# Performance work log

Hardware: AMD Instinct MI355X
Metric: run time of the kernel (lower is better)

## Reference

```python
"""Hybrid Fourier / gated-linear-attention diffusion backbone: one inference step.

Trunk of DEPTH interleaved layers. Layer l runs three sub-layers:
  half-step SwiGLU FFN (residual weight 1/2)
  -> token mixer (l mod 2): 0 = FNet-style Fourier mixing over 4 channel groups,
     1 = bidirectional chunked GLA (gated linear attention, low-rank decay gates)
  -> half-step SwiGLU FFN (residual weight 1/2).
Every sub-layer: x + w * gate * RMSNorm_post(f(RMSNorm_pre(x) * (1 + scale) + shift)),
with (shift, scale, gate) per sub-layer from SiLU(cond) @ ada_w[l] + ada_b[l].
Context tokens use cond = c_ctx and see only context; latent tokens use cond = c.
The Fourier mixer treats context and latent as separate sequences; the GLA latent
scans (forward and backward) start from the final context scan state of their direction.
Latent q/k of GLA get axial 2-D rotary positions (row = t // GRID_W, col = t % GRID_W);
context carries no position.

Inputs:
  x_prompt  (BATCH, SEQ, D_MODEL)          context tokens of new requests
  x_sample  (DEC_BATCH, DEC_SEQ, D_MODEL)  noisy latent grid tokens
  state_gla (DEC_BATCH, N_GLA_LAYERS, 2, GLA_HEADS, HEAD_K, HEAD_V) cached final context
            scan states of every GLA layer (axis 2: 0 = forward, 1 = backward direction)
  c         (DEC_BATCH, D_MODEL) conditioning of the latent requests
  c_ctx     (D_MODEL,) learned context modulation vector
  weights (see setup_inputs)
Outputs (tuple):
  y_prompt      (BATCH, SEQ, D_MODEL)
  y_sample      (DEC_BATCH, DEC_SEQ, D_MODEL)
  new_state_gla (BATCH, N_GLA_LAYERS, 2, GLA_HEADS, HEAD_K, HEAD_V)
"""
import jax, jax.numpy as jnp
from jax import lax

D_MODEL = 2048
BATCH = 16
SEQ = 256
DEPTH = 2
DEC_BATCH = 2
DEC_SEQ = 1024

GRID_W = 64
N_MIXERS = 2
N_FOURIER_LAYERS = (DEPTH + 1) // 2
N_GLA_LAYERS = DEPTH // 2
N_MOD = 9
D_FF = 5632
FOURIER_GROUPS = 4
FOURIER_GROUP_W = D_MODEL // FOURIER_GROUPS
GLA_HEADS = 4
DK_TOT = D_MODEL // 2
DV_TOT = D_MODEL
HEAD_K = DK_TOT // GLA_HEADS
HEAD_V = DV_TOT // GLA_HEADS
GATE_RANK = 16
GATE_TAU = 16.0
CHUNK = 64
ROPE_PAIRS = HEAD_K // 4
ROPE_BASE = 10000.0
EPS = 1e-6
GLA_IN_COLS = 4 * DK_TOT + 2 * DV_TOT + 2 * GATE_RANK
GLA_SPLITS = [DK_TOT, 2 * DK_TOT, 3 * DK_TOT, 4 * DK_TOT, 4 * DK_TOT + DV_TOT,
              4 * DK_TOT + 2 * DV_TOT, 4 * DK_TOT + 2 * DV_TOT + GATE_RANK]


def rms_norm(x, g):
    xf = x.astype(jnp.float32)
    y = xf * lax.rsqrt(jnp.mean(xf * xf, axis=-1, keepdims=True) + EPS)
    return (y * g.astype(jnp.float32)).astype(x.dtype)


def modulation(cond, w, b):
    m = jax.nn.silu(cond) @ w + b
    return m.reshape(cond.shape[0], N_MOD, D_MODEL)


def pre_mod(x, g, m, k):
    return rms_norm(x, g) * (1 + m[:, 3 * k + 1, None, :]) + m[:, 3 * k, None, :]


def post_add(x, out, g, m, k, w):
    return x + w * m[:, 3 * k + 2, None, :] * rms_norm(out, g)


def swiglu(h, w_gu, w_down):
    gate, up = jnp.split(h @ w_gu, 2, axis=-1)
    return (jax.nn.silu(gate) * up) @ w_down


def fourier_mix(h, w):
    B, T, _ = h.shape
    hg = h.astype(jnp.float32).reshape(B, T, FOURIER_GROUPS, FOURIER_GROUP_W)
    f = jnp.fft.fft2(hg, axes=(1, 3), norm='ortho').real
    return f.reshape(B, T, D_MODEL).astype(h.dtype) @ w


def axial_rope(rows):
    row = jnp.repeat(jnp.arange(rows), GRID_W).astype(jnp.float32)
    col = jnp.tile(jnp.arange(GRID_W), rows).astype(jnp.float32)
    inv = ROPE_BASE ** (-jnp.arange(ROPE_PAIRS, dtype=jnp.float32) / ROPE_PAIRS)
    ang = jnp.concatenate([row[:, None] * inv, col[:, None] * inv], axis=-1)
    return jnp.cos(ang), jnp.sin(ang)


def apply_rope(x, rope):
    cos, sin = rope
    c = cos[None, :, None, :]
    s = sin[None, :, None, :]
    xr = x.astype(jnp.float32).reshape(x.shape[:-1] + (HEAD_K // 2, 2))
    xe, xo = xr[..., 0], xr[..., 1]
    out = jnp.stack([xe * c - xo * s, xe * s + xo * c], axis=-1)
    return out.reshape(x.shape).astype(x.dtype)


def gla_scan(q, k, v, g, s0):
    B, T, H, _ = q.shape
    n = T // CHUNK

    def chunks(a):
        return a.astype(jnp.float32).reshape(B, n, CHUNK, H, a.shape[-1]).transpose(1, 0, 3, 2, 4)

    causal = jnp.tril(jnp.ones((CHUNK, CHUNK), dtype=bool))[:, :, None]

    def step(S, inp):
        qc, kc, vc, gc = inp
        b = jnp.cumsum(gc, axis=2)
        o_inter = jnp.einsum('bhik,bhkv->bhiv', qc * jnp.exp(b), S)
        diff = b[:, :, :, None, :] - b[:, :, None, :, :]
        decay = jnp.exp(jnp.where(causal, diff, -jnp.inf))
        scores = jnp.einsum('bhik,bhjk,bhijk->bhij', qc, kc, decay)
        o = o_inter + jnp.einsum('bhij,bhjv->bhiv', scores, vc)
        b_last = b[:, :, -1:, :]
        S = jnp.exp(b_last[:, :, 0, :, None]) * S + jnp.einsum(
            'bhjk,bhjv->bhkv', kc * jnp.exp(b_last - b), vc)
        return S, o

    S, o = lax.scan(step, s0.astype(jnp.float32), (chunks(q), chunks(k), chunks(v), chunks(g)))
    o = o.transpose(1, 0, 3, 2, 4).reshape(B, T, H, v.shape[-1])
    return o.astype(v.dtype), S.astype(v.dtype)


def gla_mix(h, w_in, wg_up, b_g, g_norm, w_out, s0, rope):
    B, T, _ = h.shape
    qf, kf, qb, kb, v, r, lr_f, lr_b = jnp.split(h @ w_in, GLA_SPLITS, axis=-1)

    def heads(a):
        return a.reshape(B, T, GLA_HEADS, -1)

    qf, kf, qb, kb, v, r = (heads(a) for a in (qf, kf, qb, kb, v, r))
    if rope is not None:
        qf, kf, qb, kb = (apply_rope(a, rope) for a in (qf, kf, qb, kb))

    def log_decay(lr, d):
        return heads(jax.nn.log_sigmoid((lr @ wg_up[d] + b_g[d]).astype(jnp.float32)) / GATE_TAU)

    scale = HEAD_K ** -0.5
    o_f, s_f = gla_scan(qf * scale, kf, v, log_decay(lr_f, 0), s0[:, 0])

    def flip(a):
        return jnp.flip(a, axis=1)

    o_b, s_b = gla_scan(flip(qb) * scale, flip(kb), flip(v), flip(log_decay(lr_b, 1)), s0[:, 1])
    o = rms_norm(o_f + flip(o_b), g_norm) * jax.nn.silu(r)
    return o.reshape(B, T, DV_TOT) @ w_out, jnp.stack([s_f, s_b], axis=1)


def trunk(x, cond, gla_init, rope, ada_w, ada_b, norm_pre, norm_post, ffn_w_gate_up,
          ffn_w_down, fourier_w, gla_w_in, gla_w_gate_up, gla_b_gate, gla_norm, gla_w_out):
    B = x.shape[0]
    states = []
    for l in range(DEPTH):
        m = modulation(cond, ada_w[l], ada_b[l])
        h = pre_mod(x, norm_pre[l, 0], m, 0)
        x = post_add(x, swiglu(h, ffn_w_gate_up[l, 0], ffn_w_down[l, 0]), norm_post[l, 0], m, 0, 0.5)
        h = pre_mod(x, norm_pre[l, 1], m, 1)
        j = l // N_MIXERS
        if l % N_MIXERS == 0:
            out = fourier_mix(h, fourier_w[j])
        else:
            if gla_init is None:
                s0 = jnp.zeros((B, 2, GLA_HEADS, HEAD_K, HEAD_V), x.dtype)
            else:
                s0 = gla_init[:, j]
            out, st = gla_mix(h, gla_w_in[j], gla_w_gate_up[j], gla_b_gate[j], gla_norm[j],
                              gla_w_out[j], s0, rope)
            states.append(st)
        x = post_add(x, out, norm_post[l, 1], m, 1, 1.0)
        h = pre_mod(x, norm_pre[l, 2], m, 2)
        x = post_add(x, swiglu(h, ffn_w_gate_up[l, 1], ffn_w_down[l, 1]), norm_post[l, 2], m, 2, 0.5)
    return x, states


def setup_inputs(seed: int = 0) -> dict:
    key = jax.random.key(seed)
    ks = jax.random.split(key, 17)
    f32 = jnp.float32
    nrm = lambda k, s, sc: jax.random.normal(k, s, f32) * sc
    return {
        'x_prompt': nrm(ks[0], (BATCH, SEQ, D_MODEL), 1.0),
        'x_sample': nrm(ks[1], (DEC_BATCH, DEC_SEQ, D_MODEL), 1.0),
        'state_gla': nrm(ks[2], (DEC_BATCH, N_GLA_LAYERS, 2, GLA_HEADS, HEAD_K, HEAD_V), 0.5),
        'c': nrm(ks[3], (DEC_BATCH, D_MODEL), 1.0),
        'c_ctx': nrm(ks[4], (D_MODEL,), 1.0),
        'ada_w': nrm(ks[5], (DEPTH, D_MODEL, N_MOD * D_MODEL), 0.5 * D_MODEL ** -0.5),
        'ada_b': nrm(ks[6], (DEPTH, N_MOD * D_MODEL), 0.02),
        'norm_pre': 1.0 + nrm(ks[7], (DEPTH, 3, D_MODEL), 0.02),
        'norm_post': 1.0 + nrm(ks[8], (DEPTH, 3, D_MODEL), 0.02),
        'ffn_w_gate_up': nrm(ks[9], (DEPTH, 2, D_MODEL, 2 * D_FF), D_MODEL ** -0.5),
        'ffn_w_down': nrm(ks[10], (DEPTH, 2, D_FF, D_MODEL), D_FF ** -0.5),
        'fourier_w': nrm(ks[11], (N_FOURIER_LAYERS, D_MODEL, D_MODEL), D_MODEL ** -0.5),
        'gla_w_in': nrm(ks[12], (N_GLA_LAYERS, D_MODEL, GLA_IN_COLS), D_MODEL ** -0.5),
        'gla_w_gate_up': nrm(ks[13], (N_GLA_LAYERS, 2, GATE_RANK, DK_TOT), GATE_RANK ** -0.5),
        'gla_b_gate': nrm(ks[14], (N_GLA_LAYERS, 2, DK_TOT), 0.1),
        'gla_norm': 1.0 + nrm(ks[15], (N_GLA_LAYERS, HEAD_V), 0.02),
        'gla_w_out': nrm(ks[16], (N_GLA_LAYERS, DV_TOT, D_MODEL), DV_TOT ** -0.5),
    }


def reference(x_prompt, x_sample, state_gla, c, c_ctx, ada_w, ada_b, norm_pre, norm_post,
              ffn_w_gate_up, ffn_w_down, fourier_w, gla_w_in, gla_w_gate_up, gla_b_gate,
              gla_norm, gla_w_out):
    y_prompt, ctx_states = trunk(x_prompt, c_ctx[None, :], None, None, ada_w, ada_b, norm_pre,
                                 norm_post, ffn_w_gate_up, ffn_w_down, fourier_w, gla_w_in,
                                 gla_w_gate_up, gla_b_gate, gla_norm, gla_w_out)
    new_state_gla = jnp.stack(ctx_states, axis=1)
    rows = x_sample.shape[1] // GRID_W
    rope = axial_rope(rows)
    y_sample, _ = trunk(x_sample, c, state_gla, rope, ada_w, ada_b, norm_pre, norm_post,
                        ffn_w_gate_up, ffn_w_down, fourier_w, gla_w_in, gla_w_gate_up,
                        gla_b_gate, gla_norm, gla_w_out)
    return (y_prompt, y_sample, new_state_gla)
```

## Files before the change

kernel.hip:

```cpp
#include <hip/hip_runtime.h>
#include <hip/hip_cooperative_groups.h>
#include <cstdio>
#include <cstdint>
namespace cg = cooperative_groups;

#define LAS __attribute__((address_space(3)))
typedef unsigned short bf16_t;
typedef short bf16x8 __attribute__((ext_vector_type(8)));
typedef float f32x4 __attribute__((ext_vector_type(4)));
typedef float f32x2 __attribute__((ext_vector_type(2)));
typedef unsigned u32x4 __attribute__((ext_vector_type(4)));
typedef unsigned u32x2 __attribute__((ext_vector_type(2)));

constexpr int D = 2048, FF = 5632, NCTX = 4096, MROWS = 6144, NMOD = 9 * D;
constexpr int PLD = 6400;
constexpr float EPS = 1e-6f;
constexpr int LDS_BYTES = 157696 + 64, LDS_BARST = 157696;

constexpr size_t MiB = 1u << 20;
constexpr size_t WS_PTRTAB = 32768;
constexpr size_t WS_MOD = 1 * MiB, WS_SQ = 2 * MiB, WS_EL = 3 * MiB, WS_FCT = 4 * MiB, WS_CTC = 5 * MiB, WS_CTL = 6 * MiB;
constexpr size_t WS_LR = 11 * MiB;
constexpr size_t WS_COMB = 12 * MiB;
constexpr size_t WS_W1 = 16 * MiB, WS_W2 = 192 * MiB, WS_FW = 280 * MiB, WS_WO = 288 * MiB, WS_WA = 296 * MiB, WS_WV = 322 * MiB;
// ... 531 lines not shown
    unsigned* cnt = (unsigned*)(F.ws + WS_PCNT + (size_t)(slot * 32 + pm) * 256);
    asm volatile("s_waitcnt vmcnt(0)" ::: "memory");
    __syncthreads();
    if (F.tid == 0) {
        __hip_atomic_fetch_add(cnt, 1u, __ATOMIC_RELAXED, __HIP_MEMORY_SCOPE_AGENT);
        unsigned sp = 0;
        while (__hip_atomic_load(cnt, __ATOMIC_RELAXED, __HIP_MEMORY_SCOPE_AGENT) < 8u) { __builtin_amdgcn_s_sleep(1); if (++sp > (1u << 22)) break; }
        __builtin_amdgcn_fence(__ATOMIC_ACQUIRE, "agent");
        asm volatile("s_waitcnt vmcnt(0)" ::: "memory");
    }
    __syncthreads();
    const int lp = (s - 1) / 3, kp = (s - 1) % 3, l = s / 3, k = s % 3;
#pragma unroll
    for (int q = 0; q < 3; ++q) { const int r = rbase + q;
        const int cidx = r < NCTX ? 0 : 1 + ((r - NCTX) >> 10);
        const f32x4* Gp = (const f32x4*)(COMB + (size_t)(((lp * 3 + cidx) * 3 + kp) * 3 + 0) * D);
        const f32x4* Ap = (const f32x4*)(COMB + (size_t)(((l * 3 + cidx) * 3 + k) * 3 + 1) * D);
        const f32x4* Bp = (const f32x4*)(COMB + (size_t)(((l * 3 + cidx) * 3 + k) * 3 + 2) * D);
        const u32x2* o4 = (const u32x2*)(OUTB + (size_t)r * D);
        f32x4 g[8], a[8], b[8]; u32x2 ov[8];
        const float part = lane < 32 ? __hip_atomic_load(SQ + (size_t)r * 32 + lane, __ATOMIC_RELAXED, __HIP_MEMORY_SCOPE_AGENT) : 0.f;
#pragma unroll
        for (int j = 0; j < 8; ++j) { ov[j] = o4[lane + 64 * j]; g[j] = Gp[lane + 64 * j]; }
        if (s < 6) {
#pragma unroll
            for (int j = 0; j < 8; ++j) { a[j] = Ap[lane + 64 * j]; b[j] = Bp[lane + 64 * j]; }
        }
        const float rs = rsqrtf(wave_sum(part) * (1.0f / D) + EPS);
#pragma unroll
        for (int j = 0; j < 8; ++j) {
            const f32x4 o = {__uint_as_float(ov[j].x << 16), __uint_as_float(ov[j].x & 0xffff0000u), __uint_as_float(ov[j].y << 16), __uint_as_float(ov[j].y & 0xffff0000u)};
            x[q][j] += g[j] * (o * rs); }
#pragma unroll
        for (int j = 0; j < 8; ++j) ((f32x4*)(F.out + (size_t)r * D))[lane + 64 * j] = x[q][j];
        if (s == 4 && lane < 32) WSP(float, WS_LR)[(size_t)r * 32 + lane] = 0.f;
        if (s < 6) {
            float ss = 0.f;
#pragma unroll
            for (int j = 0; j < 8; ++j) ss += (x[q][j][0] * x[q][j][0] + x[q][j][1] * x[q][j][1]) + (x[q][j][2] * x[q][j][2] + x[q][j][3] * x[q][j][3]);
            const float rr = rsqrtf(wave_sum(ss) * (1.0f / D) + EPS);
            u32x2* hb = (u32x2*)(HB + (size_t)r * D);
#pragma unroll
            for (int j = 0; j < 8; ++j) { const f32x4 h = x[q][j] * rr * a[j] + b[j]; u32x2 o; o.x = cvt_pk_bf16(h[0], h[1]); o.y = cvt_pk_bf16(h[2], h[3]); hb[lane + 64 * j] = o; }
        }
    }
}

__device__ __forceinline__ void g2_phase(Frame& F) {
    LAS float* Gs = (LAS float*)F.lds;
    LAS float* Tot = (LAS float*)(F.lds + 65536);
    LAS float* LRs = (LAS float*)(F.lds + 65536 + 2048);
    LAS bf16_t* KHs = (LAS bf16_t*)(F.lds + 65536 + 2048 + 4096);
    const int tid = F.tid, ch = tid & 255, th = __builtin_amdgcn_readfirstlane(tid >> 8);
    const bf16_t* P = WSP(bf16_t, WS_P); bf16_t* QT = WSP(bf16_t, WS_QT); bf16_t* KT = WSP(bf16_t, WS_KT); bf16_t* KHT = WSP(bf16_t, WS_KHT); float* EL = WSP(float, WS_EL);
    for (int it = blockIdx.x; it < 768; it += gridDim.x) {
        const int cgk = it >> 3, d = (it >> 2) & 1, h = it & 3;
        int b, c, row0, lat;
        if (cgk < 64) { b = cgk >> 2; c = cgk & 3; row0 = b * 256 + c * 64; lat = 0; } else { const int cl = cgk - 64; b = cl >> 4; c = cl & 15; row0 = NCTX + b * 1024 + c * 64; lat = 1; }
        const int chd = h * 256 + ch;
        for (int e = tid; e < 1024; e += 512) { const int i = e >> 4, rk = e & 15; LRs[e] = WSP(float, WS_LR)[(size_t)(row0 + i) * 32 + d * 16 + rk]; }
        float wg[16];
#pragma unroll
        for (int rk = 0; rk < 16; ++rk) wg[rk] = F.ggu[(size_t)(d * 16 + rk) * 1024 + chd];
        const float bg = F.gbg[d * 1024 + chd];
        __syncthreads();
        float run = 0.f;
        for (int ii = 0; ii < 32; ++ii) {
            const int i = d == 0 ? th * 32 + ii : th * 32 + 31 - ii;
            float xg = bg;
#pragma unroll
            for (int q4 = 0; q4 < 4; ++q4) { const f32x4 l4 = *(const LAS f32x4*)(LRs + i * 16 + q4 * 4);
                xg += l4[0] * wg[q4 * 4] + l4[1] * wg[q4 * 4 + 1] + l4[2] * wg[q4 * 4 + 2] + l4[3] * wg[q4 * 4 + 3]; }
            const float g = (fminf(xg, 0.f) - __logf(1.0f + __expf(-fabsf(xg)))) * 0.0625f;
            run += g; Gs[i * 256 + ch] = run;
        }
        Tot[th * 256 + ch] = run;
        __syncthreads();
        const float tot0 = Tot[ch], tot1 = Tot[256 + ch], total = tot0 + tot1;
        const float fix = (d == 0) ? (th == 1 ? tot0 : 0.f) : (th == 0 ? tot1 : 0.f);
        const int p = ch >> 1;
        const float inv = exp2f(-(float)(p & 63) * (13.287712379549449f / 64.0f));
        const int qcol = (d ? 2048 : 0) + chd, kcol = (d ? 3072 : 1024) + chd;
        const float elc = __expf(total);
        bf16_t qraw[32], kraw[32];
#pragma unroll
        for (int ii = 0; ii < 32; ++ii) { const size_t row = (size_t)(row0 + th * 32 + ii); qraw[ii] = P[row * PLD + qcol]; kraw[ii] = P[row * PLD + kcol]; }
#pragma unroll
        for (int ii = 0; ii < 32; ++ii) {
            const int i = th * 32 + ii; const size_t row = (size_t)(row0 + i);
            const float bb = Gs[i * 256 + ch] + fix;
            float qv = bf2f(qraw[ii]), kv = bf2f(kraw[ii]);
            if (lat) {
                const float ang = (float)(p < 64 ? c : i) * inv; const float sn = __sinf(ang), cs = __cosf(ang);
                const float qo = __shfl_xor(qv, 1), ko = __shfl_xor(kv, 1);
                if (ch & 1) { qv = qo * sn + qv * cs; kv = ko * sn + kv * cs; } else { qv = qv * cs - qo * sn; kv = kv * cs - ko * sn; }
            }
            const float qt = qv * 0.0625f * __expf(bb), kt = kv * __expf(-bb), kh = kt * elc;
            QT[((size_t)d * MROWS + row) * 1024 + chd] = (bf16_t)(cvt_pk_bf16(qt, 0.f) & 0xffffu);
            KT[((size_t)d * MROWS + row) * 1024 + chd] = (bf16_t)(cvt_pk_bf16(kt, 0.f) & 0xffffu);
            KHs[ch * 72 + i] = (bf16_t)(cvt_pk_bf16(kh, 0.f) & 0xffffu);
        }
        if (th == 0) EL[(size_t)(d * 96 + cgk) * 1024 + chd] = elc;
        __syncthreads();
        { const int rch = tid >> 1, hf = tid & 1;
          bf16_t* dst = (lat ? KHT + (size_t)2 * 16 * 1024 * 256 + ((size_t)((d * 2 + b) * 1024 + h * 256 + rch)) * 1024 : KHT + ((size_t)((d * 16 + b) * 1024 + h * 256 + rch)) * 256) + c * 64 + hf * 32;
          const LAS u32x4* src = (const LAS u32x4*)(KHs + rch * 72 + hf * 32);
#pragma unroll
          for (int j = 0; j < 4; ++j) ((u32x4*)dst)[j] = src[j]; }
        __syncthreads();
    }
}

constexpr int SC_QS = 0, SC_KS = 33792, SC_STS = 67584, SC_KHS = 101376, SC_VS = 138240, SC_PS = 147456, SC_ELS = 156672;
__device__ __forceinline__ int scan_item(int c, int G, int k) {
    if (G == 256) { const int x = c & 7, y = c >> 3, vs = y & 7;
        if (y < 16) { if (k == 0) return ((x + 8 * (y >> 3)) << 3) | vs; if (k < 3) return 128 + (((x + 8 * ((y >> 3) * 2 + (k - 1))) << 3) | vs); return -1; }
        return k < 6 ? 128 + (((32 + x + 8 * (((y - 16) >> 3) * 6 + k)) << 3) | vs) : -1; }
    const int id = k * G + c; return id < 1152 ? id : -1;
}
__device__ __forceinline__ void scan_phase(Frame& F) {
    const int tid = F.tid, lane = F.lane, w = F.wave, fr = lane & 15, fq = lane >> 4;
    LAS unsigned char* lds = F.lds;
    const bf16_t* QT = WSP(bf16_t, WS_QT); const bf16_t* KT = WSP(bf16_t, WS_KT); const bf16_t* KHT = WSP(bf16_t, WS_KHT); const bf16_t* VT = WSP(bf16_t, WS_VT);
    const float* EL = WSP(float, WS_EL); bf16_t* O = WSP(bf16_t, WS_O);
    for (int kk_ = 0;; ++kk_) {
        const int id = scan_item(blockIdx.x, gridDim.x, kk_); if (id < 0) break;
        const int lat = id < 128, ii = lat ? id : id - 128, vs = ii & 7, d = (ii >> 3) & 1, h = (ii >> 4) & 3, b = ii >> 6;
        const int T = lat ? 1024 : 256, nch = T >> 6, rowb = lat ? NCTX + b * 1024 : b * 256;
        const bf16_t* Qp = QT + ((size_t)d * MROWS + rowb) * 1024 + h * 256;
        const bf16_t* Kp = KT + ((size_t)d * MROWS + rowb) * 1024 + h * 256;
        const bf16_t* KHp = lat ? KHT + (size_t)2 * 16 * 1024 * 256 + ((size_t)((d * 2 + b) * 1024 + h * 256)) * 1024 : KHT + ((size_t)((d * 16 + b) * 1024 + h * 256)) * 256;
        const bf16_t* Vp = lat ? VT + (size_t)16 * 2048 * 256 + ((size_t)(b * 2048 + h * 512 + vs * 64)) * 1024 : VT + ((size_t)(b * 2048 + h * 512 + vs * 64)) * 256;
        const float* ELp = EL + (size_t)(d * 96 + (lat ? 64 + b * 16 : b * 4)) * 1024 + h * 256;
        bf16_t* Op = O + ((size_t)d * MROWS + rowb) * D + h * 512 + vs * 64;
        f32x4 acc[2][4];
        float zz = 0.f; asm volatile("" : "+v"(zz));
        if (lat) { const float* S0 = F.state + ((size_t)((b * 2 + d) * 4 + h)) * 256 * 512 + vs * 64;
            int sb = (w * 32 + 4 * fq) * 512 + fr; asm volatile("" : "+v"(sb));
#pragma unroll
            for (int ct = 0; ct < 2; ++ct)
#pragma unroll
                for (int vt = 0; vt < 4; ++vt)
#pragma unroll
                    for (int jj = 0; jj < 4; ++jj) acc[ct][vt][jj] = S0[sb + (ct * 16 + jj) * 512 + vt * 16]; }
        else {
#pragma unroll
            for (int ct = 0; ct < 2; ++ct)
#pragma unroll
                for (int vt = 0; vt < 4; ++vt) acc[ct][vt] = (f32x4){zz, zz, zz, zz}; }
#define SC_WRITE_STS() do { _Pragma("unroll") for (int ct = 0; ct < 2; ++ct) _Pragma("unroll") for (int vt = 0; vt < 4; ++vt) { u32x2 o_; o_.x = cvt_pk_bf16(acc[ct][vt][0], acc[ct][vt][1]); o_.y = cvt_pk_bf16(acc[ct][vt][2], acc[ct][vt][3]); \
            *(LAS u32x2*)(lds + SC_STS + (vt * 16 + fr) * 528 + (w * 32 + ct * 16 + 4 * fq) * 2) = o_; } } while (0)
        SC_WRITE_STS();
        u32x4 pq[4], pk[4], ph[4], pv; f32x4 pe = {zz, zz, zz, zz};
#define SC_LOAD(cc) do { const int c_ = (cc); \
            _Pragma("unroll") for (int q = 0; q < 4; ++q) { const int e = tid + 512 * q, row = e >> 5, ck = e & 31; \
                pq[q] = *(const u32x4*)(Qp + (size_t)(c_ * 64 + row) * 1024 + ck * 8); pk[q] = *(const u32x4*)(Kp + (size_t)(c_ * 64 + row) * 1024 + ck * 8); } \
            _Pragma("unroll") for (int q = 0; q < 4; ++q) { const int e = tid + 512 * q, row = e >> 3, ck = e & 7; ph[q] = *(const u32x4*)(KHp + (size_t)row * T + c_ * 64 + ck * 8); } \
            { const int row = tid >> 3, ck = tid & 7; pv = *(const u32x4*)(Vp + (size_t)row * T + c_ * 64 + ck * 8); } \
            if (tid < 64) pe = *(const f32x4*)(ELp + (size_t)c_ * 1024 + tid * 4); } while (0)
#define SC_STORE() do { \
            _Pragma("unroll") for (int q = 0; q < 4; ++q) { const int e = tid + 512 * q, row = e >> 5, ck = e & 31; \
                *(LAS u32x4*)(lds + SC_QS + row * 528 + ck * 16) = pq[q]; *(LAS u32x4*)(lds + SC_KS + row * 528 + ck * 16) = pk[q]; } \
            _Pragma("unroll") for (int q = 0; q < 4; ++q) { const int e = tid + 512 * q, row = e >> 3, ck = e & 7; *(LAS u32x4*)(lds + SC_KHS + row * 144 + ck * 16) = ph[q]; } \
            { const int row = tid >> 3, ck = tid & 7; *(LAS u32x4*)(lds + SC_VS + row * 144 + ck * 16) = pv; } \
            if (tid < 64) *(LAS f32x4*)(lds + SC_ELS + tid * 16) = pe; } while (0)
        SC_LOAD(d == 0 ? 0 : nch - 1);
        const int itile = w >> 1, t2 = (w & 1) * 2;
        for (int s = 0; s < nch; ++s) {
            const int c = d == 0 ? s : nch - 1 - s;
            SC_STORE();
            __syncthreads();
            if (s + 1 < nch) SC_LOAD(d == 0 ? s + 1 : nch - 2 - s);
#define SC_LD8(dst, off) do { _Pragma("unroll") for (int kk = 0; kk < 8; ++kk) dst[kk] = *(const LAS bf16x8*)(lds + (off) + kk * 64); } while (0)
#define SC_MM8(accv, af, bf_) do { f32x4 acc2_ = {zz, zz, zz, zz}; _Pragma("unroll") for (int kk = 0; kk < 4; ++kk) { accv = __builtin_amdgcn_mfma_f32_16x16x32_bf16(af[kk], bf_[kk], accv, 0, 0, 0); \
        acc2_ = __builtin_amdgcn_mfma_f32_16x16x32_bf16(af[kk + 4], bf_[kk + 4], acc2_, 0, 0, 0); } accv += acc2_; } while (0)
#define SC_KEEP8(x) asm volatile("" :: "v"(x[0]), "v"(x[1]), "v"(x[2]), "v"(x[3]), "v"(x[4]), "v"(x[5]), "v"(x[6]), "v"(x[7]))
            bf16x8 qf[8], fa[8];
            const int qoff = SC_QS + (itile * 16 + fr) * 528 + fq * 16;
            const int jt0 = t2, jt1 = t2 + 1;
            const bool live0 = d == 0 ? (jt0 <= itile) : (jt0 >= itile), live1 = d == 0 ? (jt1 <= itile) : (jt1 >= itile);
            f32x4 sc0 = {zz, zz, zz, zz}, sc1 = {zz, zz, zz, zz};
            f32x4 oa[2]; oa[0] = (f32x4){zz, zz, zz, zz}; oa[1] = (f32x4){zz, zz, zz, zz};
            SC_LD8(qf, qoff);
            if (live0) { SC_LD8(fa, SC_KS + (jt0 * 16 + fr) * 528 + fq * 16); __builtin_amdgcn_sched_barrier(0); SC_MM8(sc0, fa, qf); SC_KEEP8(fa); __builtin_amdgcn_sched_barrier(0); }
            if (live1) { SC_LD8(fa, SC_KS + (jt1 * 16 + fr) * 528 + fq * 16); __builtin_amdgcn_sched_barrier(0); SC_MM8(sc1, fa, qf); SC_KEEP8(fa); __builtin_amdgcn_sched_barrier(0); }
            SC_LD8(fa, SC_STS + ((t2 + 0) * 16 + fr) * 528 + fq * 16); __builtin_amdgcn_sched_barrier(0); SC_MM8(oa[0], fa, qf); SC_KEEP8(fa); __builtin_amdgcn_sched_barrier(0);
            SC_LD8(fa, SC_STS + ((t2 + 1) * 16 + fr) * 528 + fq * 16); __builtin_amdgcn_sched_barrier(0); SC_MM8(oa[1], fa, qf); SC_KEEP8(fa); SC_KEEP8(qf); __builtin_amdgcn_sched_barrier(0);
            { const int iabs = itile * 16 + fr;
#pragma unroll
              for (int jj = 0; jj < 4; ++jj) { const int j0 = jt0 * 16 + 4 * fq + jj, j1 = jt1 * 16 + 4 * fq + jj;
                  const bool ok0 = live0 && (d == 0 ? (j0 <= iabs) : (j0 >= iabs)), ok1 = live1 && (d == 0 ? (j1 <= iabs) : (j1 >= iabs));
                  sc0[jj] = ok0 ? sc0[jj] : 0.f; sc1[jj] = ok1 ? sc1[jj] : 0.f; }
              u32x2 o0, o1; o0.x = cvt_pk_bf16(sc0[0], sc0[1]); o0.y = cvt_pk_bf16(sc0[2], sc0[3]); o1.x = cvt_pk_bf16(sc1[0], sc1[1]); o1.y = cvt_pk_bf16(sc1[2], sc1[3]);
              *(LAS u32x2*)(lds + SC_PS + (itile * 16 + fr) * 144 + (jt0 * 16 + 4 * fq) * 2) = o0;
              *(LAS u32x2*)(lds + SC_PS + (itile * 16 + fr) * 144 + (jt1 * 16 + 4 * fq) * 2) = o1; }
            __syncthreads();
            bf16x8 pf[2], va[2][2];
#pragma unroll
            for (int kk = 0; kk < 2; ++kk) pf[kk] = *(const LAS bf16x8*)(lds + SC_PS + (itile * 16 + fr) * 144 + kk * 64 + fq * 16);
#pragma unroll
            for (int v2 = 0; v2 < 2; ++v2)
#pragma unroll
                for (int kk = 0; kk < 2; ++kk) va[v2][kk] = *(const LAS bf16x8*)(lds + SC_VS + ((t2 + v2) * 16 + fr) * 144 + kk * 64 + fq * 16);
            __builtin_amdgcn_sched_barrier(0);
#pragma unroll
            for (int v2 = 0; v2 < 2; ++v2) { const int vt = t2 + v2;
#pragma unroll
                for (int kk = 0; kk < 2; ++kk) oa[v2] = __builtin_amdgcn_mfma_f32_16x16x32_bf16(va[v2][kk], pf[kk], oa[v2], 0, 0, 0);
                { u32x2 ob_; ob_.x = cvt_pk_bf16(oa[v2][0], oa[v2][1]); ob_.y = cvt_pk_bf16(oa[v2][2], oa[v2][3]); *(u32x2*)(Op + (size_t)(c * 64 + itile * 16 + fr) * D + vt * 16 + 4 * fq) = ob_; } }
            __builtin_amdgcn_sched_barrier(0);
            bf16x8 kf[2][2], vb[4][2]; f32x4 el4[2];
#pragma unroll
            for (int ct = 0; ct < 2; ++ct) { el4[ct] = *(const LAS f32x4*)(lds + SC_ELS + (w * 32 + ct * 16 + 4 * fq) * 4);
#pragma unroll
                for (int kk = 0; kk < 2; ++kk) kf[ct][kk] = *(const LAS bf16x8*)(lds + SC_KHS + (w * 32 + ct * 16 + fr) * 144 + kk * 64 + fq * 16); }
#pragma unroll
            for (int vt = 0; vt < 4; ++vt)
#pragma unroll
                for (int kk = 0; kk < 2; ++kk) vb[vt][kk] = *(const LAS bf16x8*)(lds + SC_VS + (vt * 16 + fr) * 144 + kk * 64 + fq * 16);
            __builtin_amdgcn_sched_barrier(0);
#pragma unroll
            for (int ct = 0; ct < 2; ++ct)
#pragma unroll
                for (int vt = 0; vt < 4; ++vt) { acc[ct][vt] = acc[ct][vt] * el4[ct];
#pragma unroll
                    for (int kk = 0; kk < 2; ++kk) acc[ct][vt] = __builtin_amdgcn_mfma_f32_16x16x32_bf16(kf[ct][kk], vb[vt][kk], acc[ct][vt], 0, 0, 0); }
#undef SC_LD8
#undef SC_MM8
#undef SC_KEEP8
            SC_WRITE_STS();
            __syncthreads();
        }
        if (!lat) { float* So = F.out + (size_t)MROWS * D + ((size_t)((b * 2 + d) * 4 + h)) * 256 * 512 + vs * 64;
            int sb = (w * 32 + 4 * fq) * 512 + fr; asm volatile("" : "+v"(sb));
#pragma unroll
            for (int ct = 0; ct < 2; ++ct)
#pragma unroll
                for (int vt = 0; vt < 4; ++vt)
#pragma unroll
                    for (int jj = 0; jj < 4; ++jj) So[sb + (ct * 16 + jj) * 512 + vt * 16] = acc[ct][vt][jj]; }
#undef SC_WRITE_STS
#undef SC_LOAD
#undef SC_STORE
    }
}

__device__ __forceinline__ void g4_phase(Frame& F) {
    const int gw = blockIdx.x * 8 + F.wave, NGW = gridDim.x * 8, lane = F.lane;
    const bf16_t* O = WSP(bf16_t, WS_O); const bf16_t* P = WSP(bf16_t, WS_P); bf16_t* ON = WSP(bf16_t, WS_ON);
    for (int r = gw; r < MROWS; r += NGW) {
        const u32x2* o0 = (const u32x2*)(O + (size_t)r * D); const u32x2* o1 = (const u32x2*)(O + ((size_t)MROWS + r) * D);
        const u32x2* rg = (const u32x2*)(P + (size_t)r * PLD + 4096);
        f32x4 o[8]; u32x2 oa_[8], ob_[8], rv_[8]; const f32x4 gn0 = ((const f32x4*)F.gnorm)[lane], gn1 = ((const f32x4*)F.gnorm)[lane + 64];
#pragma unroll
        for (int j = 0; j < 8; ++j) { oa_[j] = o0[lane + 64 * j]; ob_[j] = o1[lane + 64 * j]; rv_[j] = rg[lane + 64 * j]; }
#pragma unroll
        for (int j = 0; j < 8; ++j) { o[j][0] = __uint_as_float(oa_[j].x << 16) + __uint_as_float(ob_[j].x << 16); o[j][1] = __uint_as_float(oa_[j].x & 0xffff0000u) + __uint_as_float(ob_[j].x & 0xffff0000u);
            o[j][2] = __uint_as_float(oa_[j].y << 16) + __uint_as_float(ob_[j].y << 16); o[j][3] = __uint_as_float(oa_[j].y & 0xffff0000u) + __uint_as_float(ob_[j].y & 0xffff0000u); }
        float rr[4];
#pragma unroll
        for (int hh = 0; hh < 4; ++hh) { float s = 0.f;
#pragma unroll
            for (int j = 2 * hh; j < 2 * hh + 2; ++j) s += (o[j][0] * o[j][0] + o[j][1] * o[j][1]) + (o[j][2] * o[j][2] + o[j][3] * o[j][3]);
            rr[hh] = rsqrtf(wave_sum(s) * (1.0f / 512.0f) + EPS); }
        u32x2* on = (u32x2*)(ON + (size_t)r * D);
#pragma unroll
        for (int j = 0; j < 8; ++j) { const f32x4 gn = (j & 1) ? gn1 : gn0; const u32x2 rv = rv_[j];
            const float r0 = __uint_as_float(rv.x << 16), r1 = __uint_as_float(rv.x & 0xffff0000u), r2 = __uint_as_float(rv.y << 16), r3 = __uint_as_float(rv.y & 0xffff0000u);
            const f32x4 v = o[j] * rr[j >> 1] * gn;
            u32x2 w_; w_.x = cvt_pk_bf16(v[0] * silu_f(r0), v[1] * silu_f(r1)); w_.y = cvt_pk_bf16(v[2] * silu_f(r2), v[3] * silu_f(r3)); on[lane + 64 * j] = w_; }
    }
}

enum { K_PRO = 0, K_ELEM, K_SWI, K_F32, K_BF, K_G2, K_SCAN, K_G4 };

template <int kind, int arg>
__device__ __forceinline__ void stage_dispatch(Frame& F, const int G, const int c) {
        if (kind == K_PRO) prologue(F);
        else if (kind == K_ELEM) elem_phase(F, arg);
        else if (kind == K_SWI) {
            pg8::Sched S{}; S.A = (const char*)WSP(bf16_t, WS_HB); S.B = (const char*)(WSP(bf16_t, WS_W1) + (size_t)arg * W1_ELEMS); S.A2 = S.A; S.B2 = S.B; S.sAz = 0; S.sBz = 0;
            S.lda = D; S.ldb = D; S.nM = 24; S.nN = 44; S.nZ = 1; S.nM2 = 0; S.nN2 = 1; S.nwg = 24 * 44; S.G = G; S.c = c; S.bm = 256;
            pg8::EpiSwiGLU<4> E{WSP(bf16_t, WS_HID), 0, 0};
            if (G == 256) {
                S.nwg = 1024;
                pg8::gemm_phase<pg8::EpiSwiGLU<4>, 4, GP_ALIGN, GP_SP2>(F.lds, F.tid, S, D / 64, E);
                pg8::Sched S2 = S; S2.A = S.A + (size_t)5120 * D * 2; S2.B = S.B + (size_t)36 * 256 * D * 2; S2.A2 = S2.A; S2.B2 = S2.B; S2.nM = 8; S2.nN = 8; S2.nwg = 64; S2.bm = 128;
                pg8::EpiSwiGLU<2> E2{WSP(bf16_t, WS_HID), 5120, 36};
                pg8::gemm_phase<pg8::EpiSwiGLU<2>, 2, false, GP_SP2>(F.lds, F.tid, S2, D / 64, E2);
            } else
            pg8::gemm_phase<pg8::EpiSwiGLU<4>, 4, GP_ALIGN, GP_SP2>(F.lds, F.tid, S, D / 64, E);
            if (arg < 3) { const int first = (G == 256) ? 64 : S.nwg % G; if (c >= first) { convert_ffn(F, arg + 1, c - first, G - first); if (arg == 1) convert_misc<2>(F, c - first, G - first); } }
        } else if (kind == K_F32) {
            pg8::Sched S{}; int nt;
            if (arg < 4) { S.A = (const char*)WSP(bf16_t, WS_HID); S.B = (const char*)(WSP(bf16_t, WS_W2) + (size_t)arg * W2_ELEMS); S.lda = FF; S.ldb = FF; nt = FF / 64; }
            else if (arg == 4) { S.A = (const char*)WSP(bf16_t, WS_FB); S.B = (const char*)WSP(bf16_t, WS_FW); S.lda = D; S.ldb = D; nt = D / 64; }
            else { S.A = (const char*)WSP(bf16_t, WS_ON); S.B = (const char*)WSP(bf16_t, WS_WO); S.lda = D; S.ldb = D; nt = D / 64; }
            S.A2 = S.A; S.B2 = S.B; S.sAz = 0; S.sBz = 0; S.nM = 32; S.nN = 8; S.nZ = 1; S.nM2 = 0; S.nN2 = 1; S.nwg = 256; S.G = G; S.c = c; S.bm = 192;
            pg8::EpiF32Sq E{WSP(bf16_t, WS_OUTF), WSP(float, WS_SQ)};
            pg8::gemm_phase<pg8::EpiF32Sq, 3, false, false>(F.lds, F.tid, S, nt, E);
        } else if (kind == K_BF) {
            pg8::Sched S{}; pg8::EpiBf16 E{}; int nt; E.mode = arg; E.wsb = F.ws; S.G = G; S.c = c; S.nM2 = 0; S.nN2 = 1; S.bm = 256;
            if (arg == pg8::M_GIN) {
                S.A = (const char*)WSP(bf16_t, WS_HB); S.B = (const char*)WSP(bf16_t, WS_WA); S.A2 = (const char*)WSP(bf16_t, WS_WV); S.B2 = (const char*)WSP(bf16_t, WS_HB);
                S.sAz = 0; S.sBz = 0; S.lda = D; S.ldb = D; S.nM = 24; S.nN = 24; S.nZ = 1; S.nM2 = 8; S.nN2 = 24; S.nwg = 576 + 192; nt = D / 64;
                E.d0 = WSP(bf16_t, WS_P); E.d1 = WSP(bf16_t, WS_VT);
            } else if (arg == pg8::M_FA) {
                S.A = (const char*)WSP(bf16_t, WS_FCT); S.B = (const char*)WSP(bf16_t, WS_HB); S.A2 = S.A; S.B2 = S.B; S.sAz = 0; S.sBz = 512 * 2;
                S.lda = 512; S.ldb = D; S.nM = 4; S.nN = 24; S.nZ = 4; S.nwg = 384; nt = 8;
                E.d0 = WSP(bf16_t, WS_YT); E.d1 = WSP(bf16_t, WS_YT) + (size_t)16 * 2048 * 512;
            } else if (arg == pg8::M_FBC) {
                S.A = (const char*)WSP(bf16_t, WS_CTC); S.B = (const char*)WSP(bf16_t, WS_YT); S.A2 = S.A; S.B2 = S.B; S.sAz = 0; S.sBz = (long)2048 * 512 * 2;
                S.lda = 512; S.ldb = 512; S.nM = 1; S.nN = 8; S.nZ = 16; S.nwg = 128; nt = 8;
                E.d0 = WSP(bf16_t, WS_FB); E.d1 = E.d0;
            } else {
                S.A = (const char*)WSP(bf16_t, WS_CTL); S.B = (const char*)(WSP(bf16_t, WS_YT) + (size_t)16 * 2048 * 512); S.A2 = S.A; S.B2 = S.B; S.sAz = 0; S.sBz = (long)2048 * 2048 * 2;
                S.lda = D; S.ldb = D; S.nM = 4; S.nN = 8; S.nZ = 2; S.nwg = 64; nt = 32; S.c = (G == 256) ? ((c + 128) & 255) : c;
                E.d0 = WSP(bf16_t, WS_FB); E.d1 = E.d0;
            }
            pg8::gemm_phase<pg8::EpiBf16, 4, GP_ALIGN, GP_SP2>(F.lds, F.tid, S, nt, E);
            if (arg == pg8::M_FA) { const int first = S.nwg % G; if (first > 0 && c >= first) convert_misc<1>(F, c - first, G - first); else if (first == 0) convert_misc<1>(F, c, G); }
            if (arg == pg8::M_GIN) {
                pg8::Sched S2{}; S2.A = (const char*)WSP(bf16_t, WS_HB); S2.B = (const char*)(WSP(bf16_t, WS_WA) + (size_t)6144 * D); S2.A2 = S2.A; S2.B2 = S2.B; S2.sAz = 512; S2.sBz = 512;
                S2.lda = D; S2.ldb = D; S2.nM = 24; S2.nN = 1; S2.nZ = 8; S2.nM2 = 0; S2.nN2 = 1; S2.nwg = 192; S2.G = G; S2.c = c; S2.bm = 256;
                pg8::EpiLrAtomic E2{WSP(float, WS_LR)};
                pg8::gemm_phase<pg8::EpiLrAtomic, 4, false, GP_SP2>(F.lds, F.tid, S2, 4, E2);
            }
            if (arg == pg8::M_FBL) { if (S.c >= S.nwg) { const int np = G - S.nwg; convert_misc<4>(F, S.c - S.nwg, np > 0 ? np : 1); } else if (G <= S.nwg) convert_misc<4>(F, c, G); }
        } else if (kind == K_G2) g2_phase(F);
        else if (kind == K_SCAN) scan_phase(F);
        else g4_phase(F);
}

#define LDP(i) ((const float*)(w_ + ldoff(tab, (i))))
#define STAGE_SETUP() \
        { int t_ = threadIdx.x; asm volatile("" : "+v"(t_)); F.tid = t_; F.lane = t_ & 63; F.wave = __builtin_amdgcn_readfirstlane(t_ >> 6); \
          size_t z_ = 0; asm volatile("" : "+s"(z_)); unsigned char* w_ = args.ws + z_; F.ws = w_; \
          const long long* tab = (const long long*)(w_ + WS_PTRTAB); \
          F.xp = LDP(0); F.xs = LDP(1); F.state = LDP(2); F.cnd = LDP(3); F.cctx = LDP(4); F.adaw = LDP(5); F.adab = LDP(6); F.npre = LDP(7); F.npost = LDP(8); \
          F.wgu = LDP(9); F.wdn = LDP(10); F.fw = LDP(11); F.gin = LDP(12); F.ggu = LDP(13); F.gbg = LDP(14); F.gnorm = LDP(15); F.gout = LDP(16); F.out = (float*)LDP(17); \
        }
__global__ void __launch_bounds__(512, 2) fwd_megakernel(Args args) {
    extern __shared__ __attribute__((aligned(16))) unsigned char lds_raw[];
    cg::grid_group grid = cg::this_grid();
    Frame F;
    F.lds = (LAS unsigned char*)lds_raw;
    const int G = gridDim.x, c = blockIdx.x;
    if (threadIdx.x < 16) ((LAS unsigned*)(F.lds + LDS_BARST))[threadIdx.x] = 0u;
    if (threadIdx.x == 0) { long long* tab = (long long*)(args.ws + WS_PTRTAB); const char* wb = (const char*)args.ws;
#pragma unroll
        for (int i = 0; i < 17; ++i) tab[i] = (long long)((const char*)args.in[i] - wb);
        tab[17] = (long long)((const char*)args.out - wb);
        __threadfence(); }
    __syncthreads();
    const XcdBarrier xbar = xcd_barrier_post((unsigned*)args.ws, (volatile LAS unsigned*)(F.lds + LDS_BARST));
#define RUN_STAGE(KIND, ARG, SYNC) do { constexpr int kind = (KIND), arg = (ARG); \
        STAGE_SETUP(); \
        stage_dispatch<kind, arg>(F, G, c); \
        if (SYNC) { if ((SYNC) == 2 && args.ws == nullptr) grid.sync(); xcd_barrier(xbar); } } while (0)
#define RUN_F32E(ARG, S, SLOT) do { \
        STAGE_SETUP(); \
        stage_dispatch<K_F32, (ARG)>(F, G, c); \
        if (G == 256) { pg8::Sched S_{}; S_.nM = 32; S_.nN = 8; S_.nZ = 1; S_.nM2 = 0; S_.nN2 = 1; S_.nwg = 256; S_.G = G; S_.c = c; S_.bm = 192; S_.lda = D; S_.ldb = D; S_.A = (const char*)F.ws; S_.B = S_.A; S_.A2 = S_.A; S_.B2 = S_.A; \
            pg8::Unit u_; (void)S_.next(0, u_); fused_elem(F, (S), (SLOT), u_.pm, u_.pn); } \
        else { xcd_barrier(xbar); STAGE_SETUP(); elem_phase(F, (S)); } \
        if ((S) < 6) xcd_barrier(xbar); } while (0)
    RUN_STAGE(K_PRO, 0, 2);
    RUN_STAGE(K_ELEM, 0, 1); RUN_STAGE(K_SWI, 0, 1); RUN_F32E(0, 1, 0);
    RUN_STAGE(K_BF, pg8::M_FA, 1); RUN_STAGE(K_BF, pg8::M_FBC, 0); RUN_STAGE(K_BF, pg8::M_FBL, 1); RUN_F32E(4, 2, 1);
    RUN_STAGE(K_SWI, 1, 1); RUN_F32E(1, 3, 2);
    RUN_STAGE(K_SWI, 2, 1); RUN_F32E(2, 4, 3);
    RUN_STAGE(K_BF, pg8::M_GIN, 1); RUN_STAGE(K_G2, 0, 1); RUN_STAGE(K_SCAN, 0, 1); RUN_STAGE(K_G4, 0, 1); RUN_F32E(5, 5, 4);
    RUN_STAGE(K_SWI, 3, 1); RUN_F32E(3, 6, 5);
#undef RUN_F32E
#undef RUN_STAGE
}

extern "C" void kernel_launch(void* const* d_in, const int* in_sizes, int n_in, void* d_out, int out_size, void* d_ws, size_t ws_size, hipStream_t stream) {
    static int grid_blocks = 0;
    if (grid_blocks == 0) {
        if (n_in != 17 || ws_size < WS_END) { fprintf(stderr, "kernel_launch: unexpected inputs (n_in %d, ws %zu)\n", n_in, ws_size); grid_blocks = -1; return; }
        int dev = 0, cus = 0, per_cu = 0;
        (void)hipGetDevice(&dev);
        (void)hipDeviceGetAttribute(&cus, hipDeviceAttributeMultiprocessorCount, dev);
        if (hipFuncSetAttribute((const void*)fwd_megakernel, hipFuncAttributeMaxDynamicSharedMemorySize, LDS_BYTES) != hipSuccess) { fprintf(stderr, "kernel_launch: hipFuncSetAttribute failed\n"); grid_blocks = -1; return; }
        if (hipOccupancyMaxActiveBlocksPerMultiprocessor(&per_cu, (const void*)fwd_megakernel, 512, LDS_BYTES) != hipSuccess || per_cu < 1) { fprintf(stderr, "kernel_launch: occupancy query failed (%d)\n", per_cu); (void)hipGetLastError(); per_cu = 1; }
        grid_blocks = cus * per_cu;
    }
    if (grid_blocks < 0) return;
    if (hipMemsetAsync(d_ws, 0, 131072, stream) != hipSuccess) { fprintf(stderr, "kernel_launch: memset of barrier words failed\n"); return; }
    Args a{};
    for (int i = 0; i < 17; ++i) a.in[i] = (const float*)d_in[i];
    a.out = (float*)d_out; a.ws = (unsigned char*)d_ws;
    void* kargs[] = {&a};
    hipError_t e = hipLaunchCooperativeKernel((const void*)fwd_megakernel, dim3(grid_blocks), dim3(512), kargs, LDS_BYTES, stream);
    if (e != hipSuccess) fprintf(stderr, "cooperative launch failed: %s (grid %d)\n", hipGetErrorString(e), grid_blocks);
// ... 2 lines not shown
```

Baseline: 2.328 ms.

## Split GLA chunk prefetch into Q/K and K/V/decay stages to drop a barrier

The chunked GLA scan's single prefetch is split into two parts. The Q/K tiles for the next chunk are written to LDS right after the score barrier, once the current Q/K are no longer read. The K-hat/V/decay tiles are written after the state-update barrier. This removes the separate store-plus-barrier at the top of each chunk iteration and issues global loads two chunks ahead. It also drops the asm keep-alive constraints on the fragment registers. In exchange, prefetch registers stay live over a longer span, which may raise register pressure and reduce occupancy.

```diff
diff --git a/kernel.hip b/kernel.hip
--- a/kernel.hip
+++ b/kernel.hip
@@ -707,25 +707,28 @@
             *(LAS u32x2*)(lds + SC_STS + (vt * 16 + fr) * 528 + (w * 32 + ct * 16 + 4 * fq) * 2) = o_; } } while (0)
         SC_WRITE_STS();
         u32x4 pq[4], pk[4], ph[4], pv; f32x4 pe = {zz, zz, zz, zz};
-#define SC_LOAD(cc) do { const int c_ = (cc); \
+#define SC_LOAD_QK(cc) do { const int c_ = (cc); \
             _Pragma("unroll") for (int q = 0; q < 4; ++q) { const int e = tid + 512 * q, row = e >> 5, ck = e & 31; \
-                pq[q] = *(const u32x4*)(Qp + (size_t)(c_ * 64 + row) * 1024 + ck * 8); pk[q] = *(const u32x4*)(Kp + (size_t)(c_ * 64 + row) * 1024 + ck * 8); } \
+                pq[q] = *(const u32x4*)(Qp + (size_t)(c_ * 64 + row) * 1024 + ck * 8); pk[q] = *(const u32x4*)(Kp + (size_t)(c_ * 64 + row) * 1024 + ck * 8); } } while (0)
+#define SC_LOAD_KVE(cc) do { const int c_ = (cc); \
             _Pragma("unroll") for (int q = 0; q < 4; ++q) { const int e = tid + 512 * q, row = e >> 3, ck = e & 7; ph[q] = *(const u32x4*)(KHp + (size_t)row * T + c_ * 64 + ck * 8); } \
             { const int row = tid >> 3, ck = tid & 7; pv = *(const u32x4*)(Vp + (size_t)row * T + c_ * 64 + ck * 8); } \
             if (tid < 64) pe = *(const f32x4*)(ELp + (size_t)c_ * 1024 + tid * 4); } while (0)
-#define SC_STORE() do { \
+#define SC_STORE_QK() do { \
             _Pragma("unroll") for (int q = 0; q < 4; ++q) { const int e = tid + 512 * q, row = e >> 5, ck = e & 31; \
-                *(LAS u32x4*)(lds + SC_QS + row * 528 + ck * 16) = pq[q]; *(LAS u32x4*)(lds + SC_KS + row * 528 + ck * 16) = pk[q]; } \
+                *(LAS u32x4*)(lds + SC_QS + row * 528 + ck * 16) = pq[q]; *(LAS u32x4*)(lds + SC_KS + row * 528 + ck * 16) = pk[q]; } } while (0)
+#define SC_STORE_KVE() do { \
             _Pragma("unroll") for (int q = 0; q < 4; ++q) { const int e = tid + 512 * q, row = e >> 3, ck = e & 7; *(LAS u32x4*)(lds + SC_KHS + row * 144 + ck * 16) = ph[q]; } \
             { const int row = tid >> 3, ck = tid & 7; *(LAS u32x4*)(lds + SC_VS + row * 144 + ck * 16) = pv; } \
             if (tid < 64) *(LAS f32x4*)(lds + SC_ELS + tid * 16) = pe; } while (0)
-        SC_LOAD(d == 0 ? 0 : nch - 1);
+#define SC_CH(s_) (d == 0 ? (s_) : nch - 1 - (s_))
+        SC_LOAD_QK(SC_CH(0)); SC_LOAD_KVE(SC_CH(0));
+        SC_STORE_QK(); SC_STORE_KVE();
+        __syncthreads();
+        if (nch > 1) { SC_LOAD_QK(SC_CH(1)); SC_LOAD_KVE(SC_CH(1)); }
         const int itile = w >> 1, t2 = (w & 1) * 2;
         for (int s = 0; s < nch; ++s) {
-            const int c = d == 0 ? s : nch - 1 - s;
-            SC_STORE();
-            __syncthreads();
-            if (s + 1 < nch) SC_LOAD(d == 0 ? s + 1 : nch - 2 - s);
+            const int c = SC_CH(s);
 #define SC_LD8(dst, off) do { _Pragma("unroll") for (int kk = 0; kk < 8; ++kk) dst[kk] = *(const LAS bf16x8*)(lds + (off) + kk * 64); } while (0)
 #define SC_MM8(accv, af, bf_) do { f32x4 acc2_ = {zz, zz, zz, zz}; _Pragma("unroll") for (int kk = 0; kk < 4; ++kk) { accv = __builtin_amdgcn_mfma_f32_16x16x32_bf16(af[kk], bf_[kk], accv, 0, 0, 0); \
         acc2_ = __builtin_amdgcn_mfma_f32_16x16x32_bf16(af[kk + 4], bf_[kk + 4], acc2_, 0, 0, 0); } accv += acc2_; } while (0)
@@ -737,10 +740,10 @@
             f32x4 sc0 = {zz, zz, zz, zz}, sc1 = {zz, zz, zz, zz};
             f32x4 oa[2]; oa[0] = (f32x4){zz, zz, zz, zz}; oa[1] = (f32x4){zz, zz, zz, zz};
             SC_LD8(qf, qoff);
-            if (live0) { SC_LD8(fa, SC_KS + (jt0 * 16 + fr) * 528 + fq * 16); __builtin_amdgcn_sched_barrier(0); SC_MM8(sc0, fa, qf); SC_KEEP8(fa); __builtin_amdgcn_sched_barrier(0); }
-            if (live1) { SC_LD8(fa, SC_KS + (jt1 * 16 + fr) * 528 + fq * 16); __builtin_amdgcn_sched_barrier(0); SC_MM8(sc1, fa, qf); SC_KEEP8(fa); __builtin_amdgcn_sched_barrier(0); }
-            SC_LD8(fa, SC_STS + ((t2 + 0) * 16 + fr) * 528 + fq * 16); __builtin_amdgcn_sched_barrier(0); SC_MM8(oa[0], fa, qf); SC_KEEP8(fa); __builtin_amdgcn_sched_barrier(0);
-            SC_LD8(fa, SC_STS + ((t2 + 1) * 16 + fr) * 528 + fq * 16); __builtin_amdgcn_sched_barrier(0); SC_MM8(oa[1], fa, qf); SC_KEEP8(fa); SC_KEEP8(qf); __builtin_amdgcn_sched_barrier(0);
+            if (live0) { SC_LD8(fa, SC_KS + (jt0 * 16 + fr) * 528 + fq * 16); __builtin_amdgcn_sched_barrier(0); SC_MM8(sc0, fa, qf); __builtin_amdgcn_sched_barrier(0); }
+            if (live1) { SC_LD8(fa, SC_KS + (jt1 * 16 + fr) * 528 + fq * 16); __builtin_amdgcn_sched_barrier(0); SC_MM8(sc1, fa, qf); __builtin_amdgcn_sched_barrier(0); }
+            SC_LD8(fa, SC_STS + ((t2 + 0) * 16 + fr) * 528 + fq * 16); __builtin_amdgcn_sched_barrier(0); SC_MM8(oa[0], fa, qf); __builtin_amdgcn_sched_barrier(0);
+            SC_LD8(fa, SC_STS + ((t2 + 1) * 16 + fr) * 528 + fq * 16); __builtin_amdgcn_sched_barrier(0); SC_MM8(oa[1], fa, qf); __builtin_amdgcn_sched_barrier(0);
             { const int iabs = itile * 16 + fr;
 #pragma unroll
               for (int jj = 0; jj < 4; ++jj) { const int j0 = jt0 * 16 + 4 * fq + jj, j1 = jt1 * 16 + 4 * fq + jj;
@@ -750,6 +753,7 @@
               *(LAS u32x2*)(lds + SC_PS + (itile * 16 + fr) * 144 + (jt0 * 16 + 4 * fq) * 2) = o0;
               *(LAS u32x2*)(lds + SC_PS + (itile * 16 + fr) * 144 + (jt1 * 16 + 4 * fq) * 2) = o1; }
             __syncthreads();
+            if (s + 1 < nch) { SC_STORE_QK(); if (s + 2 < nch) SC_LOAD_QK(SC_CH(s + 2)); }
             bf16x8 pf[2], va[2][2];
 #pragma unroll
             for (int kk = 0; kk < 2; ++kk) pf[kk] = *(const LAS bf16x8*)(lds + SC_PS + (itile * 16 + fr) * 144 + kk * 64 + fq * 16);
@@ -785,6 +789,7 @@
 #undef SC_KEEP8
             SC_WRITE_STS();
             __syncthreads();
+            if (s + 1 < nch) { SC_STORE_KVE(); if (s + 2 < nch) SC_LOAD_KVE(SC_CH(s + 2)); }
         }
         if (!lat) { float* So = F.out + (size_t)MROWS * D + ((size_t)((b * 2 + d) * 4 + h)) * 256 * 512 + vs * 64;
             int sb = (w * 32 + 4 * fq) * 512 + fr; asm volatile("" : "+v"(sb));
@@ -795,8 +800,11 @@
 #pragma unroll
                     for (int jj = 0; jj < 4; ++jj) So[sb + (ct * 16 + jj) * 512 + vt * 16] = acc[ct][vt][jj]; }
 #undef SC_WRITE_STS
-#undef SC_LOAD
-#undef SC_STORE
+#undef SC_LOAD_QK
+#undef SC_LOAD_KVE
+#undef SC_STORE_QK
+#undef SC_STORE_KVE
+#undef SC_CH
     }
 }
 
```

New measurement: 2.315 ms. No clear change (-0.6%).
